# Performance work log

Hardware: AMD Instinct MI355X
Metric: run time of the kernel (lower is better)

The kernel has to match this reference:

```python
"""Hybrid decoder trunk: DEPTH layers of a single pre-norm mixer sub-layer with three parallel
causal token mixers (xLSTM mLSTM, FoX forgetting attention, multi-scale causal pooling), merged by
per-channel sigmoid gates (Griffin-style), followed by one output projection and a residual add.
A final RMSNorm closes the trunk.

Input  x: (BATCH, SEQ, D_MODEL) float32
Output  : (BATCH, SEQ, D_MODEL)
"""
import jax, jax.numpy as jnp
from jax import lax
import numpy as np

D_MODEL = 1024
BATCH = 2
SEQ = 8192
DEPTH = 2

ML_HEADS = 4
ML_WIDTH = D_MODEL
ML_HEAD_DIM = ML_WIDTH // ML_HEADS
ML_CHUNK = 64
CONV_WIDTH = 4
FOX_HEADS = 8
FOX_WIDTH = D_MODEL
FOX_HEAD_DIM = FOX_WIDTH // FOX_HEADS
Q_BLOCK = 128
POOL_GROUPS = 4
POOL_WIDTH = D_MODEL
POOL_GROUP_DIM = POOL_WIDTH // POOL_GROUPS
POOL_WINDOWS = (2, 4, 8, 16)
N_BRANCH = 3
EPS = 1e-6

SPLIT_SIZES = ((ML_WIDTH,) * 5 + (ML_HEADS,) * 2 + (FOX_WIDTH,) * 4 + (FOX_HEADS,)
               + (POOL_WIDTH,) * 2 + (N_BRANCH * D_MODEL,))
N_IN = sum(SPLIT_SIZES)
SPLIT_POINTS = tuple(np.cumsum(SPLIT_SIZES)[:-1].tolist())


def rmsnorm(x, g):
    xf = x.astype(jnp.float32)
    r = lax.rsqrt(jnp.mean(xf * xf, axis=-1, keepdims=True) + EPS)
    return (xf * r).astype(x.dtype) * g


def causal_depthwise_conv(x, w):
    K = w.shape[0]
    S = x.shape[1]
    xp = jnp.pad(x, ((0, 0), (K - 1, 0), (0, 0)))
    out = xp[:, 0:S] * w[0]
    for kk in range(1, K):
        out = out + xp[:, kk:kk + S] * w[kk]
    return out


def mlstm_chunkwise(q, k, v, i_pre, f_pre):
    """Stabilised mLSTM, chunkwise-parallel. q,k,v: (B,S,H,dh); i_pre,f_pre: (B,S,H).
    Returns h: (B,S,H,dh) float32 (before output gate)."""
    B, S, H, dh = q.shape
    L = ML_CHUNK
    nc = S // L
    q = q.astype(jnp.float32) * (dh ** -0.5)
    k = k.astype(jnp.float32)
    v = v.astype(jnp.float32)
    log_f = jax.nn.log_sigmoid(f_pre.astype(jnp.float32))
    i_g = i_pre.astype(jnp.float32)

    def to_chunks(a):
        a = a.reshape((B, nc, L, H) + a.shape[3:])
        return jnp.moveaxis(a, (1, 3), (0, 2))

    tri = jnp.tril(jnp.ones((L, L), dtype=bool))

    def step(carry, inp):
        C, n, m = carry
        qc, kc, vc, ic, fc = inp
        b = jnp.cumsum(fc, axis=-1)
        D = b[..., :, None] - b[..., None, :] + ic[..., None, :]
        D = jnp.where(tri, D, -jnp.inf)
        inter = b + m[..., None]
        m_t = jnp.maximum(inter, jnp.max(D, axis=-1))
        w_inter = jnp.exp(inter - m_t)
        P = jnp.exp(D - m_t[..., None]) * jnp.einsum('bhtd,bhsd->bhts', qc, kc)
        num = (w_inter[..., None] * jnp.einsum('bhvk,bhtk->bhtv', C, qc)
               + jnp.einsum('bhts,bhsv->bhtv', P, vc))
        den = w_inter * jnp.einsum('bhk,bhtk->bht', n, qc) + jnp.sum(P, axis=-1)
        h = num / jnp.maximum(jnp.abs(den), jnp.exp(-m_t))[..., None]
        bL = b[..., -1]
        dec = bL[..., None] - b + ic
        m_new = jnp.maximum(bL + m, jnp.max(dec, axis=-1))
        w_s = jnp.exp(dec - m_new[..., None])
        w_old = jnp.exp(bL + m - m_new)
        C_new = w_old[..., None, None] * C + jnp.einsum('bhsv,bhsk->bhvk', vc * w_s[..., None], kc)
        n_new = w_old[..., None] * n + jnp.einsum('bhs,bhsk->bhk', w_s, kc)
        return (C_new, n_new, m_new), h

    init = (jnp.zeros((B, H, dh, dh), jnp.float32),
            jnp.zeros((B, H, dh), jnp.float32),
            jnp.zeros((B, H), jnp.float32))
    _, hs = lax.scan(step, init, (to_chunks(q), to_chunks(k), to_chunks(v),
                                  to_chunks(i_g), to_chunks(log_f)))
    hs = jnp.moveaxis(hs, (0, 2), (1, 3))
    return hs.reshape(B, S, H, dh)


def forgetting_attention(q, k, v, f_pre):
    """FoX causal softmax attention with cumulative log-forget bias, swept in 128-query blocks.
    q,k,v: (B,S,H,dh); f_pre: (B,S,H). Returns (B,S,H,dh)."""
    B, S, H, dh = q.shape
    scale = dh ** -0.5
    q = jnp.moveaxis(q, 2, 1)
    k = jnp.moveaxis(k, 2, 1)
    v = jnp.moveaxis(v, 2, 1)
    F = jnp.moveaxis(jnp.cumsum(jax.nn.log_sigmoid(f_pre.astype(jnp.float32)), axis=1), 2, 1)
    k_pos = jnp.arange(S)

    def block(i):
        start = i * Q_BLOCK
        qb = lax.dynamic_slice_in_dim(q, start, Q_BLOCK, axis=2)
        Fb = lax.dynamic_slice_in_dim(F, start, Q_BLOCK, axis=2)
        s = (jnp.einsum('bhqd,bhkd->bhqk', qb, k).astype(jnp.float32) * scale
             + Fb[..., :, None] - F[..., None, :])
        q_pos = start + jnp.arange(Q_BLOCK)
        s = jnp.where(k_pos[None, :] <= q_pos[:, None], s, -jnp.inf)
        p = jax.nn.softmax(s, axis=-1).astype(v.dtype)
        return jnp.einsum('bhqk,bhkd->bhqd', p, v)

    out = lax.map(block, jnp.arange(S // Q_BLOCK))
    out = jnp.moveaxis(out, 0, 2).reshape(B, H, S, dh)
    return jnp.moveaxis(out, 1, 2)


def multiscale_pool(u, pool_w, pool_scale):
    """Causal multi-scale pooling: group g averages a trailing window POOL_WINDOWS[g]
    (cumulative-sum form) minus the token itself, then a per-group linear map and a
    per-channel scale. u: (B,S,POOL_WIDTH)."""
    B, S, W = u.shape
    uf = u.astype(jnp.float32)
    cs = jnp.concatenate([jnp.zeros((B, 1, W), jnp.float32), jnp.cumsum(uf, axis=1)], axis=1)
    cs = cs.reshape(B, S + 1, POOL_GROUPS, POOL_GROUP_DIM)
    ug = uf.reshape(B, S, POOL_GROUPS, POOL_GROUP_DIM)
    t = jnp.arange(S)[:, None]
    win = jnp.array(POOL_WINDOWS, dtype=jnp.int32)[None, :]
    lo = jnp.maximum(t + 1 - win, 0)
    g_idx = jnp.arange(POOL_GROUPS)[None, :]
    win_sum = cs[:, 1:] - cs[:, lo, g_idx]
    cnt = jnp.minimum(t + 1, win).astype(jnp.float32)
    d = win_sum / cnt[None, :, :, None] - ug
    y = jnp.einsum('bsgc,gcd->bsgd', d, pool_w.astype(jnp.float32)).reshape(B, S, W)
    return (y * pool_scale).astype(u.dtype)


def hybrid_layer(x, norm_g, w_in, conv_w, ml_bi, ml_bf, ml_norm_g, fox_bf,
                 pool_w, pool_scale, w_branch, w_out):
    B, S, _ = x.shape
    h = rmsnorm(x, norm_g)
    proj = jnp.einsum('bsd,dn->bsn', h, w_in)
    (aq, ak, av, ao, az, ai, af, bq, bk, bv, bz, bf, cu, cz, gates) = jnp.split(proj, SPLIT_POINTS, axis=-1)

    qk = jax.nn.silu(causal_depthwise_conv(jnp.concatenate([aq, ak], axis=-1), conv_w))
    aq, ak = jnp.split(qk, 2, axis=-1)
    hA = mlstm_chunkwise(aq.reshape(B, S, ML_HEADS, ML_HEAD_DIM),
                         ak.reshape(B, S, ML_HEADS, ML_HEAD_DIM),
                         av.reshape(B, S, ML_HEADS, ML_HEAD_DIM),
                         ai + ml_bi, af + ml_bf)
    hA = hA * lax.rsqrt(jnp.mean(hA * hA, axis=-1, keepdims=True) + EPS)
    yA = (hA.reshape(B, S, ML_WIDTH).astype(x.dtype) * ml_norm_g
          * jax.nn.sigmoid(ao) * jax.nn.silu(az))

    hB = forgetting_attention(bq.reshape(B, S, FOX_HEADS, FOX_HEAD_DIM),
                              bk.reshape(B, S, FOX_HEADS, FOX_HEAD_DIM),
                              bv.reshape(B, S, FOX_HEADS, FOX_HEAD_DIM),
                              bf + fox_bf)
    yB = hB.reshape(B, S, FOX_WIDTH) * jax.nn.silu(bz)

    yC = multiscale_pool(cu, pool_w, pool_scale) * jax.nn.silu(cz)

    ys = jnp.stack([yA, yB, yC], axis=2)
    yb = jnp.einsum('bsnw,nwd->bsnd', ys, w_branch)
    g = jax.nn.sigmoid(gates.reshape(B, S, N_BRANCH, D_MODEL))
    merged = jnp.sum(g * yb, axis=2)
    return x + jnp.einsum('bsd,de->bse', merged, w_out)


def setup_inputs(seed: int = 0) -> dict:
    key = jax.random.key(seed)
    ks = jax.random.split(key, 16)
    f32 = jnp.float32
    nrm = lambda k, shape: jax.random.normal(k, shape, f32)
    x = nrm(ks[0], (BATCH, SEQ, D_MODEL))
    norm_g = 1.0 + 0.02 * nrm(ks[1], (DEPTH, D_MODEL))
    w_in = nrm(ks[2], (DEPTH, D_MODEL, N_IN)) * D_MODEL ** -0.5
    conv_w = nrm(ks[3], (DEPTH, CONV_WIDTH, 2 * ML_WIDTH)) * CONV_WIDTH ** -0.5
    ml_bi = 0.1 * nrm(ks[4], (DEPTH, ML_HEADS))
    ml_bf = jnp.linspace(3.0, 6.0, ML_HEADS, dtype=f32)[None, :] + 0.1 * nrm(ks[5], (DEPTH, ML_HEADS))
    ml_norm_g = 1.0 + 0.02 * nrm(ks[6], (DEPTH, ML_WIDTH))
    fox_bf = jnp.linspace(0.0, 4.0, FOX_HEADS, dtype=f32)[None, :] + 0.1 * nrm(ks[7], (DEPTH, FOX_HEADS))
    pool_w = nrm(ks[8], (DEPTH, POOL_GROUPS, POOL_GROUP_DIM, POOL_GROUP_DIM)) * POOL_GROUP_DIM ** -0.5
    pool_scale = 1.0 + 0.02 * nrm(ks[9], (DEPTH, POOL_WIDTH))
    w_branch = nrm(ks[10], (DEPTH, N_BRANCH, ML_WIDTH, D_MODEL)) * ML_WIDTH ** -0.5
    w_out = nrm(ks[11], (DEPTH, D_MODEL, D_MODEL)) * D_MODEL ** -0.5
    final_g = 1.0 + 0.02 * nrm(ks[12], (D_MODEL,))
    return {"x": x, "norm_g": norm_g, "w_in": w_in, "conv_w": conv_w, "ml_bi": ml_bi,
            "ml_bf": ml_bf, "ml_norm_g": ml_norm_g, "fox_bf": fox_bf, "pool_w": pool_w,
            "pool_scale": pool_scale, "w_branch": w_branch, "w_out": w_out, "final_g": final_g}


def reference(x, norm_g, w_in, conv_w, ml_bi, ml_bf, ml_norm_g, fox_bf,
              pool_w, pool_scale, w_branch, w_out, final_g):
    for l in range(DEPTH):
        x = hybrid_layer(x, norm_g[l], w_in[l], conv_w[l], ml_bi[l], ml_bf[l], ml_norm_g[l],
                         fox_bf[l], pool_w[l], pool_scale[l], w_branch[l], w_out[l])
    return rmsnorm(x, final_g)
```

## Files before the change

### kernel.hip

```cpp
#include <hip/hip_runtime.h>
#include <hip/hip_cooperative_groups.h>
#include <cstdio>
#include <cstdint>
namespace cg = cooperative_groups;

#ifndef MK_MULTI
#define MK_MULTI 0
#endif

namespace pg8 {
#define PG8_LAS __attribute__((address_space(3)))
typedef unsigned short bf16_t;
typedef short bf16x8 __attribute__((ext_vector_type(8)));
typedef float f32x4 __attribute__((ext_vector_type(4)));
typedef unsigned u32x4 __attribute__((ext_vector_type(4)));
constexpr int BM = 256, BK = 64, HALF = 128, HTB = HALF * BK * 2  , STAGE_BYTES = 8 * HTB, NXCD = 8, WGM = 8;

__host__ __device__ __forceinline__ int lds_byte(int r, int c) { const int st = (r >> 4) * 2 + (c >> 5), rr = r & 15, cc = c & 31, ob = rr * 64 + cc * 2; return st * 1024 + (ob ^ (((ob >> 9) & 1) << 5)); }
__host__ __device__ __forceinline__ void stage_rc(int b, int& R, int& C) { const int st = b / 1024, sb = b % 1024, swz = sb ^ (((sb >> 9) & 1) << 5); R = (st >> 1) * 16 + swz / 64; C = (st & 1) * 32 + (swz % 64) / 2; }
__host__ __device__ __forceinline__ int perm32(int rho) { const int n = rho >> 4, i = rho & 15; return 8 * (i >> 2) + 4 * n + (i & 3); }

struct Unit { int pm, pn, z; };
struct Gemm { const bf16_t* A; const bf16_t* Bt; int lda, ldb, K; };

// ... 96 lines not shown
            for (int b = 0; b < 2; ++b)
#pragma unroll
                for (int m = 0; m < 4; ++m)
#pragma unroll
                    for (int n = 0; n < 2; ++n) acc[a][b][m][n] = (f32x4){0.f, 0.f, 0.f, 0.f};
        cur = nxt; cA = nA; cB = nB; ++ui;
        if constexpr (ALIGN_EPI) { if (wr == 1) PG8_BAR; }
    }
    PG8_WAIT_V(0);
    if constexpr (!ALIGN_EPI) { if (wr == 0) PG8_BAR; }
    PG8_BAR;
    if constexpr (Epi::AFTER_DRAIN) { E.fused(acc, cur, wr, wc, fr, fq, lds, wid, lane); S.done(cur); }
#undef PG8_SA
#undef PG8_SB
#undef PG8_STAGE
#undef PG8_LDA
#undef PG8_LDB
#undef PG8_MMA
#undef PG8_WAIT_V
#undef PG8_WAIT_L
#undef PG8_BAR
#undef PG8_SCHED
}
}

#ifndef PG8_SP2
#define PG8_SP2 true
#endif
#ifndef PG8_ALIGN
#define PG8_ALIGN true
#endif

using pg8::bf16_t; using pg8::bf16x8; using pg8::f32x4; using pg8::u32x4;
typedef float f32x16 __attribute__((ext_vector_type(16)));
typedef unsigned u32x2 __attribute__((ext_vector_type(2)));
#define LAS __attribute__((address_space(3)))

constexpr int M = 16384, S = 8192, D = 1024, NIN = 14352;
constexpr size_t PLANE = (size_t)M * D * 2;
constexpr float EPS = 1e-6f, LOG2E = 1.4426950408889634f;
constexpr size_t MiB = 1048576;
constexpr size_t OFF_WT1 = 12 * PLANE, OFF_WT1B = OFF_WT1 + 18 * MiB, OFF_WT2 = OFF_WT1B + 10 * MiB, OFF_WT3 = OFF_WT2 + 6 * MiB,
    OFF_HALO = OFF_WT3 + 2 * MiB, OFF_GATES = OFF_HALO + 3 * MiB, OFF_A2 = OFF_GATES + MiB, OFF_M2 = OFF_A2 + 262144, OFF_EM = OFF_M2 + 262144,
    OFF_WK = OFF_EM + 262144, OFF_F2 = OFF_WK + 262144, OFF_MP2 = OFF_F2 + 524288, OFF_NST = OFF_MP2 + 4096, OFF_KN2 = OFF_NST + 65536, OFF_QCTR = OFF_KN2 + 256, OFF_END = OFF_QCTR + 256;
constexpr size_t OFF_CST = OFF_WT1;
constexpr int LDS_BYTES = 143360;
constexpr int NPH = 21;
#ifndef ATTNMASK
#define ATTNMASK 3
#endif
#ifndef PROBE_RPT
#define PROBE_RPT 0
#endif
#ifndef PROBE_DRYMASK
#define PROBE_DRYMASK 3
#endif
#ifndef PHMASK
#define PHMASK 0x7ff
#endif

struct Args { const float* in[13]; float* out; unsigned char* ws; int ph_lo, ph_hi, dry, pad; };

__device__ __forceinline__ float bf2f(unsigned b) { return __uint_as_float(b << 16); }
__device__ __forceinline__ float bflo(unsigned w) { return __uint_as_float(w << 16); }
__device__ __forceinline__ float bfhi(unsigned w) { return __uint_as_float(w & 0xffff0000u); }
__device__ __forceinline__ unsigned pk2(float lo, float hi) { return pg8::cvt_pk_bf16(lo, hi); }
__device__ __forceinline__ float wave_sum(float v) {
#pragma unroll
    for (int o = 32; o; o >>= 1) v += __shfl_xor(v, o);
    return v; }
__device__ __forceinline__ float sigm(float x) { return 1.f / (1.f + __expf(-x)); }
__device__ __forceinline__ float silu(float x) { return x / (1.f + __expf(-x)); }
__device__ __forceinline__ float logsig(float x) { return fminf(x, 0.f) - log1pf(expf(-fabsf(x))); }
__device__ __forceinline__ int crow(int r, int hi) { return (r & 3) + 8 * (r >> 2) + 4 * hi; }

struct SchedStd {
    int nM, nN, nwg, G, c, lda, ldb;
    __device__ void init(int nM_, int nN_, int G_, int c_, int lda_, int ldb_) { nM = nM_; nN = nN_; nwg = nM * nN; G = G_; c = c_; lda = lda_; ldb = ldb_; }
    __device__ bool next(int i, pg8::Unit& u) const {
        const long L = (long)i * G + c; if (L >= nwg) return false;
        int wgid = (int)L; { const int q = nwg / 8, r = nwg % 8, xcd = wgid % 8, off = wgid / 8; wgid = (xcd < r ? xcd * (q + 1) : r * (q + 1) + (xcd - r) * q) + off; }
        const int nig = 8 * nN, gid = wgid / nig, fm = gid * 8, gsz = (nM - fm) < 8 ? (nM - fm) : 8;
        u.pm = fm + ((wgid % nig) % gsz); u.pn = (wgid % nig) / gsz; u.z = 0; return true;
    }
    __device__ __forceinline__ size_t a_off(const pg8::Unit& u) const { return (size_t)u.pm * 256 * lda * 2; }
    __device__ __forceinline__ size_t b_off(const pg8::Unit& u) const { return (size_t)u.pn * 256 * ldb * 2; }
    __device__ __forceinline__ void a_ready(const pg8::Unit&) const {}
    __device__ __forceinline__ void done(const pg8::Unit&) const {}
};
struct SchedG2 {
    int G, c;
    __device__ bool next(int i, pg8::Unit& u) const {
        const int t = (i / 3) * G + c; if (t >= 256) return false;
        const int x = t & 7, q = t >> 3; u.pm = x * 8 + (q >> 2); u.pn = q & 3; u.z = i % 3; return true;
    }
    __device__ __forceinline__ size_t a_off(const pg8::Unit& u) const { return (size_t)u.z * PLANE + (size_t)u.pm * 256 * 1024 * 2; }
    __device__ __forceinline__ size_t b_off(const pg8::Unit& u) const { return ((size_t)u.z * 1024 + (size_t)u.pn * 256) * 1024 * 2; }
    __device__ __forceinline__ void a_ready(const pg8::Unit&) const {}
    __device__ __forceinline__ void done(const pg8::Unit&) const {}
};
struct SchedA1 {
    int G, c;
    __device__ bool next(int i, pg8::Unit& u) const { const int L = i * G + c; if (L >= 128) return false; u.pm = 0; u.pn = 0; u.z = L; return true; }
    __device__ __forceinline__ size_t a_off(const pg8::Unit& u) const { const int bh = u.z >> 4, ch = u.z & 15; return ((size_t)((bh >> 2) * 1024 + (bh & 3) * 256) * 8192 + (size_t)ch * 512) * 2; }
    __device__ __forceinline__ size_t b_off(const pg8::Unit& u) const { return a_off(u); }
    __device__ __forceinline__ void a_ready(const pg8::Unit&) const {}
    __device__ __forceinline__ void done(const pg8::Unit&) const {}
};

struct EpiG1 {
    static constexpr bool PERM = true, AFTER_DRAIN = false;
    unsigned char* ws;
    __device__ __forceinline__ void operator()(const f32x4 (&acc)[2][2][4][2], const pg8::Unit& u, int wr, int wc, int fr, int fq) const {
        asm volatile("" : "+v"(fr), "+v"(fq));
        const int p9 = u.pn >> 2;
        const int dpl = (p9 < 2) ? p9 : p9 + 1;
        bf16_t* base = (bf16_t*)(ws + (size_t)dpl * PLANE);
        bf16_t* halo = (bf16_t*)(ws + OFF_HALO);
        const int cc0 = (u.pn & 3) * 256 + wc * 32 + 8 * fq;
        const int row0 = u.pm * 256 + wr * 64 + fr;
        const bool transposed = (p9 == 4 || p9 == 8), hal = (p9 == 2 || p9 == 3);
        const float sc = (p9 == 6) ? (0.08838834764831845f * LOG2E) : 1.f;
#pragma unroll
        for (int ai = 0; ai < 2; ++ai)
#pragma unroll
// ... 138 lines not shown
            const int it = base + q, id = it >> 8, nt = (it & 255) >> 4, kt = it & 15;
            bf16_t* dst;
            if (id < 9)       dst = (bf16_t*)(ws + OFF_WT1) + (size_t)(id * 1024 + nt * 64) * 1024 + kt * 64;
            else if (id < 13) { const int qq = id - 9; const int prow = (qq == 0) ? 0 : qq + 1; dst = (bf16_t*)(ws + OFF_WT1B) + (size_t)(prow * 1024 + nt * 64) * 1024 + kt * 64; }
            else if (id < 16) { const int n = id - 13; dst = (bf16_t*)(ws + OFF_WT2) + (size_t)(n * 1024 + nt * 64) * 1024 + kt * 64; }
            else              dst = (bf16_t*)(ws + OFF_WT3) + (size_t)(nt * 64) * 1024 + kt * 64;
            const int n = tid >> 3, kc = tid & 7; float v[8];
#pragma unroll
            for (int j = 0; j < 8; ++j) v[j] = scr[q * 4160 + (kc * 8 + j) * 65 + n];
            u32x4 w; w.x = pk2(v[0], v[1]); w.y = pk2(v[2], v[3]); w.z = pk2(v[4], v[5]); w.w = pk2(v[6], v[7]);
            *(u32x4*)(dst + (size_t)n * 1024 + kc * 8) = w;
        }
        __syncthreads();
    }
    for (int it = blockIdx.x; it < 256; it += gridDim.x) {
        const int g = it >> 6, kt = (it & 63) >> 2, dt = it & 3;
        LAS float* As = scr; LAS float* Bs = scr + 64 * 65;
        float acc[8];
#pragma unroll
        for (int j = 0; j < 8; ++j) acc[j] = 0.f;
        for (int cc = 0; cc < 4; ++cc) {
#pragma unroll
            for (int i = 0; i < 2; ++i) { const int r = (tid >> 4) + 32 * i, c4 = tid & 15;
                const f32x4 va = *(const f32x4*)(w_in + (size_t)(kt * 64 + r) * NIN + 9232 + g * 256 + cc * 64 + c4 * 4);
                As[r * 65 + c4 * 4 + 0] = va[0]; As[r * 65 + c4 * 4 + 1] = va[1]; As[r * 65 + c4 * 4 + 2] = va[2]; As[r * 65 + c4 * 4 + 3] = va[3];
                const f32x4 vb = *(const f32x4*)(pool_w + (size_t)(g * 256 + cc * 64 + r) * 256 + dt * 64 + c4 * 4);
                Bs[r * 64 + c4 * 4 + 0] = vb[0]; Bs[r * 64 + c4 * 4 + 1] = vb[1]; Bs[r * 64 + c4 * 4 + 2] = vb[2]; Bs[r * 64 + c4 * 4 + 3] = vb[3]; }
            __syncthreads();
            const int d = tid & 63, kg = tid >> 6;
            for (int c = 0; c < 64; ++c) { const float bv = Bs[c * 64 + d];
#pragma unroll
                for (int j = 0; j < 8; ++j) acc[j] += As[(kg * 8 + j) * 65 + c] * bv; }
            __syncthreads();
        }
        const int d = tid & 63, kg = tid >> 6;
        const float sc = pool_s[g * 256 + dt * 64 + d];
        u32x4 w; w.x = pk2(acc[0] * sc, acc[1] * sc); w.y = pk2(acc[2] * sc, acc[3] * sc); w.z = pk2(acc[4] * sc, acc[5] * sc); w.w = pk2(acc[6] * sc, acc[7] * sc);
        *(u32x4*)((bf16_t*)(ws + OFF_WT1B) + (size_t)(1024 + g * 256 + dt * 64 + d) * 1024 + kt * 64 + kg * 8) = w;
    }
    if (blockIdx.x == 0 && tid < 16) { ((unsigned*)(ws + OFF_KN2))[tid] = 0u; ((unsigned*)(ws + OFF_QCTR))[tid] = 0u; }
    LAS float* gw = (LAS float*)lds;
    __syncthreads();
    for (int e = tid; e < 16 * 1024; e += 512) { const int c = e & 15, k = e >> 4; const int col = (c < 8) ? 5120 + c : 9224 + (c - 8); gw[c * 1024 + k] = w_in[(size_t)k * NIN + col]; }
    __syncthreads();
    {
        const float* xin = (l == 0) ? a.in[0] : a.out;
        const float* ng = a.in[1] + (size_t)l * D;
        bf16_t* hb = (bf16_t*)(ws + 10 * PLANE);
        float* gates = (float*)(ws + OFF_GATES);
        const int wid = tid >> 6, lane = tid & 63;
        f32x4 gg[4];
#pragma unroll
        for (int j = 0; j < 4; ++j) gg[j] = *(const f32x4*)(ng + j * 256 + lane * 4);
        for (int row0 = blockIdx.x * 8 + wid; row0 < M; row0 += gridDim.x * 16) {
            const int row1 = row0 + gridDim.x * 8;
            f32x4 xa[2][4];
#pragma unroll
            for (int j = 0; j < 4; ++j) { xa[0][j] = *(const f32x4*)(xin + (size_t)row0 * D + j * 256 + lane * 4); xa[1][j] = (row1 < M) ? *(const f32x4*)(xin + (size_t)row1 * D + j * 256 + lane * 4) : (f32x4){0.f, 0.f, 0.f, 0.f}; }
#pragma unroll
            for (int rr = 0; rr < 2; ++rr) {
                const int row = rr ? row1 : row0;
                if (row >= M) continue;
                f32x4 xv[4]; float ss = 0.f;
#pragma unroll
                for (int j = 0; j < 4; ++j) { xv[j] = xa[rr][j]; ss += xv[j][0] * xv[j][0] + xv[j][1] * xv[j][1] + xv[j][2] * xv[j][2] + xv[j][3] * xv[j][3]; }
                ss = wave_sum(ss);
                const float r = rsqrtf(ss * (1.f / 1024.f) + EPS);
#pragma unroll
                for (int j = 0; j < 4; ++j) { xv[j] = (xv[j] * r) * gg[j]; u32x2 w; w.x = pk2(xv[j][0], xv[j][1]); w.y = pk2(xv[j][2], xv[j][3]); *(u32x2*)(hb + (size_t)row * D + j * 256 + lane * 4) = w; }
                float ga[16];
#pragma unroll
                for (int c = 0; c < 16; ++c) { float s = 0.f;
#pragma unroll
                    for (int j = 0; j < 4; ++j) { const f32x4 wv = *(const LAS f32x4*)(gw + c * 1024 + j * 256 + lane * 4); s += xv[j][0] * wv[0] + xv[j][1] * wv[1] + xv[j][2] * wv[2] + xv[j][3] * wv[3]; }
                    ga[c] = s; }
                float b8[8], b4[4], b2[2], b1;
#pragma unroll
                for (int i = 0; i < 8; ++i) { const bool hi_ = (lane & 32) != 0; const float send = hi_ ? ga[i] : ga[i + 8], keep = hi_ ? ga[i + 8] : ga[i]; b8[i] = keep + __shfl_xor(send, 32); }
#pragma unroll
                for (int i = 0; i < 4; ++i) { const bool hi_ = (lane & 16) != 0; const float send = hi_ ? b8[i] : b8[i + 4], keep = hi_ ? b8[i + 4] : b8[i]; b4[i] = keep + __shfl_xor(send, 16); }
#pragma unroll
                for (int i = 0; i < 2; ++i) { const bool hi_ = (lane & 8) != 0; const float send = hi_ ? b4[i] : b4[i + 2], keep = hi_ ? b4[i + 2] : b4[i]; b2[i] = keep + __shfl_xor(send, 8); }
                { const bool hi_ = (lane & 4) != 0; const float send = hi_ ? b2[0] : b2[1], keep = hi_ ? b2[1] : b2[0]; b1 = keep + __shfl_xor(send, 4); }
                b1 += __shfl_xor(b1, 2); b1 += __shfl_xor(b1, 1);
                if ((lane & 3) == 0) gates[(size_t)row * 16 + ((lane >> 2) & 15)] = b1;
            }
        }
    }
    __syncthreads();
}

__device__ __forceinline__ float block_excl_scan_add(float tot, LAS float* sm, int tid) {
    const int lane = tid & 63, wid = tid >> 6; float x = tot;
#pragma unroll
    for (int o = 1; o < 64; o <<= 1) { const float v = __shfl_up(x, o); if (lane >= o) x += v; }
    __syncthreads();
    if (lane == 63) sm[wid] = x;
    __syncthreads();
    float base = 0.f;
    for (int w = 0; w < wid; ++w) base += sm[w];
    return base + x - tot;
}
__device__ __forceinline__ float block_excl_scan_max(float tot, LAS float* sm, int tid) {
    const int lane = tid & 63, wid = tid >> 6; float x = tot;
#pragma unroll
    for (int o = 1; o < 64; o <<= 1) { const float v = __shfl_up(x, o); if (lane >= o) x = fmaxf(x, v); }
    __syncthreads();
    if (lane == 63) sm[wid] = x;
    __syncthreads();
    float base = -INFINITY;
    for (int w = 0; w < wid; ++w) base = fmaxf(base, sm[w]);
    const float prev = __shfl_up(x, 1);
    return fmaxf(base, lane ? prev : -INFINITY);
}
// ... 1 lines not shown
    unsigned char* ws = a.ws; const float* gates = (const float*)(ws + OFF_GATES);
    LAS float* sm = (LAS float*)lds;
    LAS float* Fs = sm + 64; LAS float* As = Fs + 8192; LAS float* Ms = As + 8192;
    const int bx = blockIdx.x;
    if (bx < 8) {
        const int b = bx >> 2, h = bx & 3; const float bi = a.in[4][l * 4 + h], bfv = a.in[5][l * 4 + h];
        float run = 0.f;
#pragma unroll 2
        for (int i = 0; i < 16; ++i) { const size_t row = (size_t)b * S + tid * 16 + i; run += logsig(gates[row * 16 + 4 + h] + bfv); Fs[tid * 16 + i] = run; }
        const float pre = block_excl_scan_add(run, sm, tid);
        float mx = -INFINITY;
#pragma unroll 2
        for (int i = 0; i < 16; ++i) { const size_t row = (size_t)b * S + tid * 16 + i; const float F = Fs[tid * 16 + i] + pre; const float av = gates[row * 16 + h] + bi - F;
            Fs[tid * 16 + i] = F; As[tid * 16 + i] = av; mx = fmaxf(mx, av); }
        const float pm = block_excl_scan_max(mx, sm + 16, tid);
        float Mrun = fmaxf(pm, 0.f);
#pragma unroll 2
        for (int i = 0; i < 16; ++i) { Mrun = fmaxf(Mrun, As[tid * 16 + i]); Ms[tid * 16 + i] = Mrun; }
        __syncthreads();
        if ((tid & 31) == 31) sm[32 + (tid >> 5)] = Mrun;
        __syncthreads();
        const float Mend = sm[32 + (tid >> 5)];
        float* A2 = (float*)(ws + OFF_A2) + (size_t)bx * S + tid * 16; float* M2 = (float*)(ws + OFF_M2) + (size_t)bx * S + tid * 16;
        float* EM = (float*)(ws + OFF_EM) + (size_t)bx * S + tid * 16; float* WK = (float*)(ws + OFF_WK) + (size_t)bx * S + tid * 16;
#pragma unroll 2
        for (int i = 0; i < 16; ++i) { const float av = As[tid * 16 + i], Mv = Ms[tid * 16 + i], F = Fs[tid * 16 + i];
            A2[i] = av * LOG2E; M2[i] = Mv * LOG2E; EM[i] = expf(-(F + Mv)); WK[i] = expf(av - Mend); }
        float* MP = (float*)(ws + OFF_MP2) + bx * 32;
        if (tid == 0) MP[0] = 0.f;
        if (tid < 16) MP[tid + 1] = sm[32 + tid] * LOG2E;
        __syncthreads();
    } else if (bx < 24) {
        const int bh = bx - 8, b = bh >> 3, h = bh & 7; const float bfv = a.in[7][l * 8 + h];
        float run = 0.f;
#pragma unroll 2
        for (int i = 0; i < 16; ++i) { const size_t row = (size_t)b * S + tid * 16 + i; run += logsig(gates[row * 16 + 8 + h] + bfv); Fs[tid * 16 + i] = run; }
        const float pre = block_excl_scan_add(run, sm, tid);
        float* F2 = (float*)(ws + OFF_F2) + (size_t)bh * S + tid * 16;
#pragma unroll 2
        for (int i = 0; i < 16; ++i) F2[i] = (Fs[tid * 16 + i] + pre) * LOG2E;
        __syncthreads();
    }
}

__device__ __forceinline__ void phase_conv(const Args& a, int l, LAS unsigned char* lds, int tid) {
    const bool dry = PROBE_RPT ? (a.dry != 0) : false;
    unsigned char* ws = a.ws;
    const float* cw = a.in[3] + (size_t)l * 4 * 2048;
    const bf16_t* halo = (const bf16_t*)(ws + OFF_HALO);
    const float* WK = (const float*)(ws + OFF_WK);
    LAS float* raw = (LAS float*)lds;
    LAS float* tb = raw + 67 * 65 + 3;
    const int r = tid >> 3, c8 = (tid & 7) * 8;
    u32x4 pv = (u32x4){0u, 0u, 0u, 0u}, ph = (u32x4){0u, 0u, 0u, 0u};
    auto issue = [&](int it) {
        const int tt = it >> 5, cs = it & 31;
        const bf16_t* pl = (const bf16_t*)(ws + (size_t)((cs >= 16) ? 4 : 3) * PLANE);
        pv = *(const u32x4*)(pl + (size_t)(tt * 64 + r) * 1024 + (cs & 15) * 64 + c8);
        if (tid < 24 && (tt & 127) != 0) ph = *(const u32x4*)(halo + ((size_t)(tt - 1) * 3 + (tid >> 3)) * 2048 + cs * 64 + c8);
        else ph = (u32x4){0u, 0u, 0u, 0u};
    };
    if (blockIdx.x < 256 * 32) issue(blockIdx.x);
    for (int it = blockIdx.x; it < 256 * 32; it += gridDim.x) {
        const int tt = it >> 5, cs = it & 31;
        const bool isk = cs >= 16;
        bf16_t* pl = (bf16_t*)(ws + (size_t)(isk ? 4 : 3) * PLANE);
        const int c0 = (cs & 15) * 64;
        { const u32x4 v = pv; LAS float* d = raw + (r + 3) * 65 + c8;
          d[0] = bflo(v.x); d[1] = bfhi(v.x); d[2] = bflo(v.y); d[3] = bfhi(v.y); d[4] = bflo(v.z); d[5] = bfhi(v.z); d[6] = bflo(v.w); d[7] = bfhi(v.w); }
        if (tid < 24) { const u32x4 v = ph; LAS float* d = raw + (tid >> 3) * 65 + c8;
            d[0] = bflo(v.x); d[1] = bfhi(v.x); d[2] = bflo(v.y); d[3] = bfhi(v.y); d[4] = bflo(v.z); d[5] = bfhi(v.z); d[6] = bflo(v.w); d[7] = bfhi(v.w); }
        __syncthreads();
        if (it + (int)gridDim.x < 256 * 32) issue(it + gridDim.x);
        float o[8];
        { const int gc = cs * 64 + c8;
#pragma unroll
          for (int j = 0; j < 8; ++j) { float s = 0.f;
#pragma unroll
              for (int kk = 0; kk < 4; ++kk) s += cw[kk * 2048 + gc + j] * raw[(r + kk) * 65 + c8 + j];
              o[j] = silu(s); } }
        if (!isk) {
#pragma unroll
            for (int j = 0; j < 8; ++j) o[j] *= 0.0625f;
        }
        { u32x4 w; w.x = pk2(o[0], o[1]); w.y = pk2(o[2], o[3]); w.z = pk2(o[4], o[5]); w.w = pk2(o[6], o[7]);
          if (!dry) *(u32x4*)(pl + (size_t)(tt * 64 + r) * 1024 + c0 + c8) = w; }
        if (isk) {
            const int b = tt >> 7, t0 = (tt & 127) * 64, hh = c0 >> 8;
            const float wk = WK[(size_t)(b * 4 + hh) * S + t0 + r];
#pragma unroll
            for (int j = 0; j < 8; ++j) tb[(c8 + j) * 65 + r] = o[j] * wk;
            __syncthreads();
            const int c = tid >> 3, t8 = (tid & 7) * 8;
            float v[8];
#pragma unroll
            for (int j = 0; j < 8; ++j) v[j] = tb[c * 65 + t8 + j];
            u32x4 w; w.x = pk2(v[0], v[1]); w.y = pk2(v[2], v[3]); w.z = pk2(v[4], v[5]); w.w = pk2(v[6], v[7]);
            if (!dry) *(u32x4*)((bf16_t*)(ws + 11 * PLANE) + (size_t)(b * 1024 + c0 + c) * 8192 + t0 + t8) = w;
        }
        __syncthreads();
    }
    {
        LAS unsigned* smx = (LAS unsigned*)lds;
        if (tid < 16) smx[tid] = 0u;
        __syncthreads();
        const int wid = tid >> 6, lane = tid & 63;
        const bf16_t* bk = (const bf16_t*)(ws + 8 * PLANE);
        float m0 = 0.f, m1 = 0.f;
        for (int rowb_ = blockIdx.x * 8 + wid; rowb_ < M; rowb_ += gridDim.x * 32) {
          u32x4 kv[4][2];
#pragma unroll
          for (int u = 0; u < 4; ++u) { const int row = rowb_ + u * gridDim.x * 8; if (row < M) { kv[u][0] = *(const u32x4*)(bk + (size_t)row * 1024 + lane * 16); kv[u][1] = *(const u32x4*)(bk + (size_t)row * 1024 + lane * 16 + 8); } else { kv[u][0] = (u32x4){0u,0u,0u,0u}; kv[u][1] = (u32x4){0u,0u,0u,0u}; } }
#pragma unroll
          for (int u = 0; u < 4; ++u) {
            const int row = rowb_ + u * gridDim.x * 8; if (row >= M) continue;
            const u32x4 v0 = kv[u][0], v1 = kv[u][1];
            float s = bflo(v0.x) * bflo(v0.x) + bfhi(v0.x) * bfhi(v0.x) + bflo(v0.y) * bflo(v0.y) + bfhi(v0.y) * bfhi(v0.y) + bflo(v0.z) * bflo(v0.z) + bfhi(v0.z) * bfhi(v0.z) + bflo(v0.w) * bflo(v0.w) + bfhi(v0.w) * bfhi(v0.w)
                    + bflo(v1.x) * bflo(v1.x) + bfhi(v1.x) * bfhi(v1.x) + bflo(v1.y) * bflo(v1.y) + bfhi(v1.y) * bfhi(v1.y) + bflo(v1.z) * bflo(v1.z) + bfhi(v1.z) * bfhi(v1.z) + bflo(v1.w) * bflo(v1.w) + bfhi(v1.w) * bfhi(v1.w);
            s += __shfl_xor(s, 1); s += __shfl_xor(s, 2); s += __shfl_xor(s, 4);
            if (row < S) m0 = fmaxf(m0, s); else m1 = fmaxf(m1, s);
          }
        }
        if ((lane & 7) == 0) { __hip_atomic_fetch_max((unsigned*)(smx + (lane >> 3)), __float_as_uint(m0), __ATOMIC_RELAXED, __HIP_MEMORY_SCOPE_WORKGROUP); __hip_atomic_fetch_max((unsigned*)(smx + 8 + (lane >> 3)), __float_as_uint(m1), __ATOMIC_RELAXED, __HIP_MEMORY_SCOPE_WORKGROUP); }
        __syncthreads();
        if (tid < 16) __hip_atomic_fetch_max((unsigned*)(ws + OFF_KN2) + tid, smx[tid], __ATOMIC_RELAXED, __HIP_MEMORY_SCOPE_AGENT);
        __syncthreads();
    }
}

__device__ __forceinline__ void phase_statescan(const Args& a, int tid) {
    const bool dry = PROBE_RPT ? (a.dry != 0) : false;
    unsigned char* ws = a.ws;
// ... 90 lines not shown
#pragma unroll
        for (int i = 0; i < VCH; ++i) { const int q = tid + i * 512, r = q >> 3, cc = q & 7; LAS unsigned char* vp = bufp + KBYTES + r * VP + (cc >> 1) * 32 + (cc & 1) * 8;
            *(LAS u32x2*)vp = (u32x2){vreg[i].x, vreg[i].y}; *(LAS u32x2*)(vp + 16) = (u32x2){vreg[i].z, vreg[i].w}; }
        if (tid < 64) ((LAS float*)(bufp + KBYTES + VBYTES))[tid] = breg;
    };
    if (MODE) {
        const int ch = qb >> 2; j0 = ch * 8; j1 = qb * 2 + 1;
        M2t = ((const float*)(ws + OFF_M2))[(size_t)bh * S + tq];
        const bf16_t* Cb = (const bf16_t*)(ws + OFF_CST) + (size_t)(bh * 16 + ch) * 65536;
        if (tid < 32) ((LAS u32x4*)red)[tid] = *(const u32x4*)((const bf16_t*)(ws + OFF_NST) + (size_t)(bh * 16 + ch) * 256 + tid * 8);
#pragma unroll 1
        for (int half = 0; half < 2; ++half)
#pragma unroll
        for (int cl = 0; cl < 2; ++cl) {
            const int ci = half * 2 + cl;
#pragma unroll
            for (int i = 0; i < KCH; ++i) { const int q = tid + i * 512, r = q >> 5, cc = q & 31; kreg[i] = *(const u32x4*)(Cb + (size_t)(ci * 64 + r) * 256 + cc * 8); }
            __syncthreads();
#pragma unroll
            for (int i = 0; i < KCH; ++i) { const int q = tid + i * 512, r = q >> 5, cc = q & 31; *(LAS u32x4*)(lds + r * KP + cc * 16) = kreg[i]; }
            __syncthreads();
            if (vh == half) {
#pragma unroll
                for (int vbl = 0; vbl < 2; ++vbl)
#pragma unroll
                    for (int ks = 0; ks < KS; ++ks) { const bf16x8 af = *(const LAS bf16x8*)(lds + (vbl * 32 + l32) * KP + (ks * 16 + hi * 8) * 2); O[cl * 2 + vbl] = MFMA32(af, QF(ks), O[cl * 2 + vbl]); }
            }
        }
        float nq = 0.f;
#pragma unroll
        for (int ks = 0; ks < KS; ++ks) { const bf16x8 qv = QF(ks); const u32x4 nv = *(const LAS u32x4*)((LAS unsigned char*)red + (ks * 16 + hi * 8) * 2);
            nq += bf2f((unsigned short)qv[0]) * bflo(nv.x) + bf2f((unsigned short)qv[1]) * bfhi(nv.x) + bf2f((unsigned short)qv[2]) * bflo(nv.y) + bf2f((unsigned short)qv[3]) * bfhi(nv.y)
                + bf2f((unsigned short)qv[4]) * bflo(nv.z) + bf2f((unsigned short)qv[5]) * bfhi(nv.z) + bf2f((unsigned short)qv[6]) * bflo(nv.w) + bf2f((unsigned short)qv[7]) * bfhi(nv.w); }
        nq += __shfl_xor(nq, 32);
        const float winter = EXP2RAW(((const float*)(ws + OFF_MP2))[bh * 32 + ch] - M2t);
#pragma unroll
        for (int vb = 0; vb < 4; ++vb)
#pragma unroll
            for (int i = 0; i < 16; ++i) O[vb][i] *= winter;
        den_inter = winter * nq;
    }
    float Bt = 0.f;
    if (!MODE) {
        float qs = 0.f;
#pragma unroll
        for (int ks = 0; ks < (MODE ? 1 : KS); ++ks)
#pragma unroll
            for (int e = 0; e < 8; ++e) { const float f = bf2f((unsigned short)qf[ks][e]); qs += f * f; }
        qs += __shfl_xor(qs, 32);
        const float kn2 = __uint_as_float(((const unsigned*)(ws + OFF_KN2))[bh]);
        Bt = sqrtf(qs * kn2) * 1.01f + rowb;
    }
    const int ntile = j1 - j0 + 1;
    gload(MODE ? j0 : j1);
    __syncthreads();
    lwrite(lds);
    __syncthreads();
    if (!MODE && ntile > 1) gload(j1 - 1);
    for (int jt = 0; jt < ntile; ++jt) {
        const int j = MODE ? (j0 + jt) : (j1 - jt);
        LAS unsigned char* cur = lds + (MODE ? 0 : (jt & 1) * BUF);
        LAS unsigned char* Ks = cur; LAS unsigned char* Vs = cur + KBYTES; LAS float* biasK = (LAS float*)(cur + KBYTES + VBYTES);
        if (j * 64 <= q0 + 31) {
            bf16x8 pb[2][2];
            const bool diag = (j * 64 + 63 > q0);
            if (MODE) {
                float ls = 0.f;
#pragma unroll
                for (int kb = 0; kb < 2; ++kb) {
                    f32x16 s1;
#pragma unroll
                    for (int i = 0; i < 16; ++i) s1[i] = 0.f;
                    int zo = 0; asm volatile("" : "+v"(zo));
                    const LAS unsigned char* qrow = Qs + (rg * 32 + l32) * KP + hi * 16 + zo;
#pragma unroll
                    for (int ks = 0; ks < KS; ++ks) { const bf16x8 af = *(const LAS bf16x8*)(Ks + (kb * 32 + l32) * KP + (ks * 16 + hi * 8) * 2); s1 = MFMA32(af, *(const LAS bf16x8*)(qrow + ks * 32), s1); }
#pragma unroll
                    for (int i4 = 0; i4 < 4; ++i4) { const f32x4 bk = *(const LAS f32x4*)(biasK + kb * 32 + 8 * i4 + 4 * hi);
#pragma unroll
                        for (int r = 0; r < 4; ++r) { const int i = i4 * 4 + r; const int key = j * 64 + kb * 32 + 8 * i4 + 4 * hi + r;
                            float w = EXP2RAW(bk[r] - M2t); if (diag && key > tq) w = 0.f;
                            const float p = s1[i] * w; s1[i] = p; ls += p; } }
#pragma unroll
                    for (int jj = 0; jj < 2; ++jj) {
                        u32x4 w; w.x = pk2(s1[8 * jj + 0], s1[8 * jj + 1]); w.y = pk2(s1[8 * jj + 2], s1[8 * jj + 3]);
                        w.z = pk2(s1[8 * jj + 4], s1[8 * jj + 5]); w.w = pk2(s1[8 * jj + 6], s1[8 * jj + 7]);
                        pb[kb][jj] = __builtin_bit_cast(bf16x8, w);
                    }
                }
                l_run += ls;
            } else {
                f32x16 s[2];
#pragma unroll
                for (int kb = 0; kb < 2; ++kb) {
#pragma unroll
                    for (int i4 = 0; i4 < 4; ++i4) { const f32x4 bk = *(const LAS f32x4*)(biasK + kb * 32 + 8 * i4 + 4 * hi);
#pragma unroll
                        for (int r = 0; r < 4; ++r) s[kb][i4 * 4 + r] = rowb - bk[r]; }
#pragma unroll
                    for (int ks = 0; ks < KS; ++ks) { const bf16x8 af = *(const LAS bf16x8*)(Ks + (kb * 32 + l32) * KP + (ks * 16 + hi * 8) * 2); s[kb] = MFMA32(af, qf[MODE ? 0 : ks], s[kb]); }
                }
                if (diag) {
#pragma unroll
                    for (int kb = 0; kb < 2; ++kb)
#pragma unroll
                        for (int i = 0; i < 16; ++i) { const int key = j * 64 + kb * 32 + crow(i, hi); if (key > tq) s[kb][i] = -INFINITY; }
                }
                float mx = -INFINITY;
#pragma unroll
                for (int kb = 0; kb < 2; ++kb)
#pragma unroll
                    for (int i = 0; i < 16; ++i) mx = fmaxf(mx, s[kb][i]);
                mx = fmaxf(mx, __shfl_xor(mx, 32));
                const float m_new = fmaxf(m_run, mx);
                const float alpha = EXP2RAW(m_run - m_new);
                float ls = 0.f;
#pragma unroll
                for (int kb = 0; kb < 2; ++kb)
#pragma unroll
                    for (int i = 0; i < 16; ++i) { const float p = EXP2RAW(s[kb][i] - m_new); s[kb][i] = p; ls += p; }
                l_run = l_run * alpha + ls; m_run = m_new;
                if (__ballot(alpha != 1.f) != 0ull) {
#pragma unroll
                    for (int vb = 0; vb < 4; ++vb)
#pragma unroll
                        for (int i = 0; i < 16; ++i) O[vb][i] *= alpha;
                }
#pragma unroll
                for (int kb = 0; kb < 2; ++kb)
#pragma unroll
                    for (int jj = 0; jj < 2; ++jj) {
                        u32x4 w; w.x = pk2(s[kb][8 * jj + 0], s[kb][8 * jj + 1]); w.y = pk2(s[kb][8 * jj + 2], s[kb][8 * jj + 3]);
                        w.z = pk2(s[kb][8 * jj + 4], s[kb][8 * jj + 5]); w.w = pk2(s[kb][8 * jj + 6], s[kb][8 * jj + 7]);
                        pb[kb][jj] = __builtin_bit_cast(bf16x8, w);
                    }
            }
#pragma unroll
            for (int vb = 0; vb < 4; ++vb)
#pragma unroll
                for (int kb = 0; kb < 2; ++kb)
#pragma unroll
                    for (int jj = 0; jj < 2; ++jj) {
                        const bf16x8 af = *(const LAS bf16x8*)(Vs + (vh * 128 + vb * 32 + l32) * VP + (kb * 2 + jj) * 32 + hi * 16);
                        O[vb] = MFMA32(af, pb[kb][jj], O[vb]);
                    }
        }
        if (jt + 1 < ntile) {
            if (!MODE) {
                const float fk_last = biasG[(j - 1) * 64 + 63];
                const bool need = !((Bt - fk_last) - m_run < -160.f);
                const unsigned long long bal = __ballot(need);
                if (lane == 0) flags[wid] = (bal != 0ull) ? 1 : 0;
                lwrite(lds + ((jt + 1) & 1) * BUF);
                __syncthreads();
                const int any = flags[0] | flags[1] | flags[2] | flags[3] | flags[4] | flags[5] | flags[6] | flags[7];
                if (!any) break;
                if (jt + 2 < ntile) gload(j - 2);
            } else {
                gload(j + 1);
                __syncthreads();
                lwrite(lds);
                __syncthreads();
            }
        }
    }
    const size_t rowoff = (size_t)(b * S + tq) * 1024;
    if (!MODE) {
        const float lt = l_run + __shfl_xor(l_run, 32);
        const float inv = 1.f / lt;
        bf16_t* bz = (bf16_t*)(ws + 1 * PLANE) + rowoff + h * 128;
#pragma unroll
        for (int vb = 0; vb < 4; ++vb)
#pragma unroll
            for (int i4 = 0; i4 < 4; ++i4) {
                bf16_t* p = bz + vb * 32 + 8 * i4 + 4 * hi;
                const u32x2 z = *(const u32x2*)p;
                u32x2 w; w.x = pk2(O[vb][i4 * 4 + 0] * inv * silu(bflo(z.x)), O[vb][i4 * 4 + 1] * inv * silu(bfhi(z.x)));
                w.y = pk2(O[vb][i4 * 4 + 2] * inv * silu(bflo(z.y)), O[vb][i4 * 4 + 3] * inv * silu(bfhi(z.y)));
                if (!dry) *(u32x2*)p = w;
            }
    } else {
        const float den = l_run + __shfl_xor(l_run, 32) + den_inter;
        const float em = ((const float*)(ws + OFF_EM))[(size_t)bh * S + tq];
        const float invd = 1.f / fmaxf(fabsf(den), em);
        float ssq = 0.f;
#pragma unroll
        for (int vb = 0; vb < 4; ++vb)
#pragma unroll
            for (int i = 0; i < 16; ++i) { O[vb][i] *= invd; ssq += O[vb][i] * O[vb][i]; }
        ssq += __shfl_xor(ssq, 32);
        if (hi == 0) red[(vh * 4 + rg) * 32 + l32] = ssq;
        __syncthreads();
        const float tot = red[rg * 32 + l32] + red[(4 + rg) * 32 + l32];
        const float rs = rsqrtf(tot * (1.f / 256.f) + EPS);
        const float* ng = a.in[6] + (size_t)l * D + h * 256 + vh * 128;
        bf16_t* az = (bf16_t*)(ws) + rowoff + h * 256 + vh * 128;
        const bf16_t* ao = (const bf16_t*)(ws + 6 * PLANE) + rowoff + h * 256 + vh * 128;
#pragma unroll
        for (int vb = 0; vb < 4; ++vb)
#pragma unroll
            for (int i4 = 0; i4 < 4; ++i4) {
                const int v = vb * 32 + 8 * i4 + 4 * hi;
                const u32x2 z = *(const u32x2*)(az + v), o = *(const u32x2*)(ao + v);
                const f32x4 g = *(const f32x4*)(ng + v);
                u32x2 w;
                w.x = pk2(O[vb][i4 * 4 + 0] * rs * g[0] * sigm(bflo(o.x)) * silu(bflo(z.x)), O[vb][i4 * 4 + 1] * rs * g[1] * sigm(bfhi(o.x)) * silu(bfhi(z.x)));
                w.y = pk2(O[vb][i4 * 4 + 2] * rs * g[2] * sigm(bflo(o.y)) * silu(bflo(z.y)), O[vb][i4 * 4 + 3] * rs * g[3] * sigm(bfhi(o.y)) * silu(bfhi(z.y)));
                if (!dry) *(u32x2*)(az + v) = w;
            }
    }
#undef QF
}

__device__ __forceinline__ void phase_attn(const Args& a, int l, LAS unsigned char* lds, int tid, const bool dry = false) {
    LAS int* slot = (LAS int*)(lds + LDS_BYTES - 16);
    unsigned* ctr = (unsigned*)(a.ws + OFF_QCTR) + (dry ? 2 : 0);
    if ((ATTNMASK & 1) && (!dry || (PROBE_DRYMASK & 1))) {
        for (;;) {
            __syncthreads();
            if (tid == 0) *slot = (int)__hip_atomic_fetch_add(ctr, 1u, __ATOMIC_RELAXED, __HIP_MEMORY_SCOPE_AGENT);
            __syncthreads();
            const int idx = *slot;
            if (idx >= 512) break;
            const int h = 7 - (idx >> 6), r = idx & 63;
            attn_unit<0>(a, l, r & 1, h, 31 - (r >> 1), lds, tid, dry);
        }
    }
    __syncthreads();
    if ((ATTNMASK & 2) && (!dry || (PROBE_DRYMASK & 2))) {
        int t2 = tid; asm volatile("" : "+v"(t2));
        for (;;) {
            __syncthreads();
            if (t2 == 0) *slot = (int)__hip_atomic_fetch_add(ctr + 1, 1u, __ATOMIC_RELAXED, __HIP_MEMORY_SCOPE_AGENT);
            __syncthreads();
            const int idx = *slot;
            if (idx >= 512) break;
            const int qm = 3 - (idx >> 7), r = idx & 127, bh = r & 7, ch = r >> 3;
            attn_unit<1>(a, l, bh >> 2, bh & 3, ch * 4 + qm, lds, t2, dry);
        }
    }
    __syncthreads();
}

__device__ __forceinline__ void phase_pool(const Args& a, int tid) {
    const bool dry = PROBE_RPT ? (a.dry != 0) : false;
    unsigned char* ws = a.ws;
    const bf16_t* cu = (const bf16_t*)(ws + 3 * PLANE); bf16_t* cz = (bf16_t*)(ws + 2 * PLANE);
    for (int idx = blockIdx.x * 512 + tid; idx < (M / 4) * 128; idx += gridDim.x * 512) {
        const int r0 = (idx >> 7) * 4, c = (idx & 127) * 8, g = c >> 8, W = 2 << g, t0 = r0 & 8191;
        u32x4 xv[19], zv[4];
#pragma unroll
        for (int i = 0; i < 19; ++i) { const int dt = i - 15; xv[i] = (dt >= 1 - W && t0 + dt >= 0) ? *(const u32x4*)(cu + (size_t)(r0 + dt) * 1024 + c) : (u32x4){0u, 0u, 0u, 0u}; }
#pragma unroll
        for (int q = 0; q < 4; ++q) zv[q] = *(const u32x4*)(cz + (size_t)(r0 + q) * 1024 + c);
#pragma unroll
        for (int q = 0; q < 4; ++q) {
            const int t = t0 + q, cnt = (t + 1 < W) ? t + 1 : W;
            float s[8];
#pragma unroll
            for (int j = 0; j < 8; ++j) s[j] = 0.f;
#pragma unroll
            for (int k = 0; k < 16; ++k) { if (k < cnt) { const u32x4 v = xv[15 + q - k];
                s[0] += bflo(v.x); s[1] += bfhi(v.x); s[2] += bflo(v.y); s[3] += bfhi(v.y); s[4] += bflo(v.z); s[5] += bfhi(v.z); s[6] += bflo(v.w); s[7] += bfhi(v.w); } }
            const float ic = 1.f / (float)cnt;
            const u32x4 cv = xv[15 + q], z = zv[q];
            const float cur[8] = {bflo(cv.x), bfhi(cv.x), bflo(cv.y), bfhi(cv.y), bflo(cv.z), bfhi(cv.z), bflo(cv.w), bfhi(cv.w)};
            const float zf[8] = {bflo(z.x), bfhi(z.x), bflo(z.y), bfhi(z.y), bflo(z.z), bfhi(z.z), bflo(z.w), bfhi(z.w)};
            float o[8];
#pragma unroll
            for (int j = 0; j < 8; ++j) o[j] = (s[j] * ic - cur[j]) * silu(zf[j]);
            u32x4 w; w.x = pk2(o[0], o[1]); w.y = pk2(o[2], o[3]); w.z = pk2(o[4], o[5]); w.w = pk2(o[6], o[7]);
            if (!dry) *(u32x4*)(cz + (size_t)(r0 + q) * 1024 + c) = w;
        }
    }
}

__device__ __forceinline__ void phase_final(const Args& a, int tid) {
    const float* fg = a.in[12]; float* out = a.out;
    const int wid = tid >> 6, lane = tid & 63;
    f32x4 gg[4];
#pragma unroll
    for (int j = 0; j < 4; ++j) gg[j] = *(const f32x4*)(fg + j * 256 + lane * 4);
    for (int row = blockIdx.x * 8 + wid; row < M; row += gridDim.x * 8) {
        f32x4 xv[4]; float ss = 0.f;
#pragma unroll
        for (int j = 0; j < 4; ++j) { xv[j] = *(const f32x4*)(out + (size_t)row * D + j * 256 + lane * 4); ss += xv[j][0] * xv[j][0] + xv[j][1] * xv[j][1] + xv[j][2] * xv[j][2] + xv[j][3] * xv[j][3]; }
        ss = wave_sum(ss);
        const float r = rsqrtf(ss * (1.f / 1024.f) + EPS);
#pragma unroll
        for (int j = 0; j < 4; ++j) *(f32x4*)(out + (size_t)row * D + j * 256 + lane * 4) = (xv[j] * r) * gg[j];
    }
}

__global__ void __launch_bounds__(512) mega(Args a0) {
    extern __shared__ __attribute__((aligned(16))) unsigned char lds_raw[];
    LAS unsigned char* lds = (LAS unsigned char*)lds_raw;
    for (int ph = a0.ph_lo; ph < a0.ph_hi; ++ph) {
        Args a = a0; asm volatile("" : "+s"(a.ws), "+s"(a.out));
        unsigned char* ws = a.ws; int G = gridDim.x, cb = blockIdx.x; asm volatile("" : "+s"(G), "+s"(cb));
        int tid = threadIdx.x; asm volatile("" : "+v"(tid));
        const int l = ph / 10, k = (ph == 20) ? 10 : ph % 10;
        if (k == 0 && (PHMASK & 1)) phase_prep(a, l, lds, tid);
        else if (k == 1 && (PHMASK >> 1 & 1)) {
            phase_scans(a, l, lds, tid);
            pg8::Gemm g{(const bf16_t*)(ws + 10 * PLANE), (const bf16_t*)(ws + OFF_WT1), 1024, 1024, 1024};
            SchedStd Sd; Sd.init(64, 36, G, cb, 1024, 1024);
            EpiG1 E{ws};
            pg8::gemm_phase<EpiG1, SchedStd, true, true>(lds, g, Sd, E, tid);
        }
        else if (k == 2 && (PHMASK >> 2 & 1)) phase_conv(a, l, lds, tid);
        else if (k == 3 && (PHMASK >> 3 & 1)) {
            pg8::Gemm g{(const bf16_t*)(ws + 5 * PLANE), (const bf16_t*)(ws + 11 * PLANE), 8192, 8192, 512};
            SchedA1 Sd{G, cb};
            EpiPlain E{(bf16_t*)(ws + OFF_CST), 256, (size_t)65536, 0};
            pg8::gemm_phase<EpiPlain, SchedA1, true, true>(lds, g, Sd, E, tid);
        }
        else if (k == 4 && (PHMASK >> 4 & 1)) phase_statescan(a, tid);
        else if (k == 5 && (PHMASK >> 5 & 1)) phase_attn(a, l, lds, tid, PROBE_RPT ? (a.dry != 0) : false);
// ... 54 lines not shown
```

Baseline: 2.820 ms.

## Use fast exp2/rcp intrinsics, widen row batching, and prefetch conv weights and prune bias

Replaces expf-based sigmoid and SiLU with hardware exp2 and reciprocal intrinsics. The RMSNorm/gate phase now loads four rows per wave iteration instead of two, and the pooling phase handles eight rows per thread so the window loads overlap more. Conv weights are held in registers when the grid size is a multiple of 32. The attention prune bias value is prefetched alongside the next tile load. Together these aim to cut transcendental cost, memory latency and redundant loads, at the price of more register pressure and slightly less accurate sigmoid.

```diff
diff --git a/kernel.hip b/kernel.hip
--- a/kernel.hip
+++ b/kernel.hip
@@ -172,6 +172,9 @@
 #ifndef PROBE_RPT
 #define PROBE_RPT 0
 #endif
+#ifndef PROBE_NOPRUNE
+#define PROBE_NOPRUNE 0
+#endif
 #ifndef PROBE_DRYMASK
 #define PROBE_DRYMASK 3
 #endif
@@ -189,8 +192,8 @@
 #pragma unroll
     for (int o = 32; o; o >>= 1) v += __shfl_xor(v, o);
     return v; }
-__device__ __forceinline__ float sigm(float x) { return 1.f / (1.f + __expf(-x)); }
-__device__ __forceinline__ float silu(float x) { return x / (1.f + __expf(-x)); }
+__device__ __forceinline__ float sigm(float x) { return __builtin_amdgcn_rcpf(1.f + __builtin_amdgcn_exp2f(-1.4426950408889634f * x)); }
+__device__ __forceinline__ float silu(float x) { return x * __builtin_amdgcn_rcpf(1.f + __builtin_amdgcn_exp2f(-1.4426950408889634f * x)); }
 __device__ __forceinline__ float logsig(float x) { return fminf(x, 0.f) - log1pf(expf(-fabsf(x))); }
 __device__ __forceinline__ int crow(int r, int hi) { return (r & 3) + 8 * (r >> 2) + 4 * hi; }
 
@@ -435,14 +438,15 @@
         f32x4 gg[4];
 #pragma unroll
         for (int j = 0; j < 4; ++j) gg[j] = *(const f32x4*)(ng + j * 256 + lane * 4);
-        for (int row0 = blockIdx.x * 8 + wid; row0 < M; row0 += gridDim.x * 16) {
-            const int row1 = row0 + gridDim.x * 8;
-            f32x4 xa[2][4];
-#pragma unroll
-            for (int j = 0; j < 4; ++j) { xa[0][j] = *(const f32x4*)(xin + (size_t)row0 * D + j * 256 + lane * 4); xa[1][j] = (row1 < M) ? *(const f32x4*)(xin + (size_t)row1 * D + j * 256 + lane * 4) : (f32x4){0.f, 0.f, 0.f, 0.f}; }
-#pragma unroll
-            for (int rr = 0; rr < 2; ++rr) {
-                const int row = rr ? row1 : row0;
+        for (int row0 = blockIdx.x * 8 + wid; row0 < M; row0 += gridDim.x * 32) {
+            f32x4 xa[4][4];
+#pragma unroll
+            for (int rr = 0; rr < 4; ++rr)
+#pragma unroll
+                for (int j = 0; j < 4; ++j) { const int rw = row0 + rr * gridDim.x * 8; xa[rr][j] = (rw < M) ? *(const f32x4*)(xin + (size_t)rw * D + j * 256 + lane * 4) : (f32x4){0.f, 0.f, 0.f, 0.f}; }
+#pragma unroll
+            for (int rr = 0; rr < 4; ++rr) {
+                const int row = row0 + rr * gridDim.x * 8;
                 if (row >= M) continue;
                 f32x4 xv[4]; float ss = 0.f;
 #pragma unroll
@@ -550,6 +554,14 @@
     LAS float* raw = (LAS float*)lds;
     LAS float* tb = raw + 67 * 65 + 3;
     const int r = tid >> 3, c8 = (tid & 7) * 8;
+    const int NIT = 256 * 32;
+    float cwr[4][8];
+    { const int cs0 = blockIdx.x & 31;
+#pragma unroll
+      for (int kk = 0; kk < 4; ++kk)
+#pragma unroll
+          for (int j = 0; j < 8; ++j) cwr[kk][j] = cw[kk * 2048 + cs0 * 64 + c8 + j]; }
+    const bool cw_fixed = (gridDim.x & 31) == 0;
     u32x4 pv = (u32x4){0u, 0u, 0u, 0u}, ph = (u32x4){0u, 0u, 0u, 0u};
     auto issue = [&](int it) {
         const int tt = it >> 5, cs = it & 31;
@@ -575,7 +587,7 @@
 #pragma unroll
           for (int j = 0; j < 8; ++j) { float s = 0.f;
 #pragma unroll
-              for (int kk = 0; kk < 4; ++kk) s += cw[kk * 2048 + gc + j] * raw[(r + kk) * 65 + c8 + j];
+              for (int kk = 0; kk < 4; ++kk) s += (cw_fixed ? cwr[kk][j] : cw[kk * 2048 + gc + j]) * raw[(r + kk) * 65 + c8 + j];
               o[j] = silu(s); } }
         if (!isk) {
 #pragma unroll
@@ -772,6 +784,7 @@
         Bt = sqrtf(qs * kn2) * 1.01f + rowb;
     }
     const int ntile = j1 - j0 + 1;
+    float fk_pref = (!MODE && ntile > 1) ? biasG[(j1 - 1) * 64 + 63] : 0.f;
     gload(MODE ? j0 : j1);
     __syncthreads();
     lwrite(lds);
@@ -867,15 +880,15 @@
         }
         if (jt + 1 < ntile) {
             if (!MODE) {
-                const float fk_last = biasG[(j - 1) * 64 + 63];
-                const bool need = !((Bt - fk_last) - m_run < -160.f);
+                const float fk_last = fk_pref;
+                const bool need = PROBE_NOPRUNE ? true : !((Bt - fk_last) - m_run < -160.f);
                 const unsigned long long bal = __ballot(need);
                 if (lane == 0) flags[wid] = (bal != 0ull) ? 1 : 0;
                 lwrite(lds + ((jt + 1) & 1) * BUF);
                 __syncthreads();
                 const int any = flags[0] | flags[1] | flags[2] | flags[3] | flags[4] | flags[5] | flags[6] | flags[7];
                 if (!any) break;
-                if (jt + 2 < ntile) gload(j - 2);
+                if (jt + 2 < ntile) { gload(j - 2); fk_pref = biasG[(j - 2) * 64 + 63]; }
             } else {
                 gload(j + 1);
                 __syncthreads();
@@ -966,15 +979,14 @@
     const bool dry = PROBE_RPT ? (a.dry != 0) : false;
     unsigned char* ws = a.ws;
     const bf16_t* cu = (const bf16_t*)(ws + 3 * PLANE); bf16_t* cz = (bf16_t*)(ws + 2 * PLANE);
-    for (int idx = blockIdx.x * 512 + tid; idx < (M / 4) * 128; idx += gridDim.x * 512) {
-        const int r0 = (idx >> 7) * 4, c = (idx & 127) * 8, g = c >> 8, W = 2 << g, t0 = r0 & 8191;
-        u32x4 xv[19], zv[4];
-#pragma unroll
-        for (int i = 0; i < 19; ++i) { const int dt = i - 15; xv[i] = (dt >= 1 - W && t0 + dt >= 0) ? *(const u32x4*)(cu + (size_t)(r0 + dt) * 1024 + c) : (u32x4){0u, 0u, 0u, 0u}; }
-#pragma unroll
-        for (int q = 0; q < 4; ++q) zv[q] = *(const u32x4*)(cz + (size_t)(r0 + q) * 1024 + c);
-#pragma unroll
-        for (int q = 0; q < 4; ++q) {
+    for (int idx = blockIdx.x * 512 + tid; idx < (M / 8) * 128; idx += gridDim.x * 512) {
+        const int r0 = (idx >> 7) * 8, c = (idx & 127) * 8, g = c >> 8, W = 2 << g, t0 = r0 & 8191;
+        u32x4 xv[23];
+#pragma unroll
+        for (int i = 0; i < 23; ++i) { const int dt = i - 15; xv[i] = (dt >= 1 - W && t0 + dt >= 0) ? *(const u32x4*)(cu + (size_t)(r0 + dt) * 1024 + c) : (u32x4){0u, 0u, 0u, 0u}; }
+#pragma unroll
+        for (int q = 0; q < 8; ++q) {
+            const u32x4 z = *(const u32x4*)(cz + (size_t)(r0 + q) * 1024 + c);
             const int t = t0 + q, cnt = (t + 1 < W) ? t + 1 : W;
             float s[8];
 #pragma unroll
@@ -983,7 +995,7 @@
             for (int k = 0; k < 16; ++k) { if (k < cnt) { const u32x4 v = xv[15 + q - k];
                 s[0] += bflo(v.x); s[1] += bfhi(v.x); s[2] += bflo(v.y); s[3] += bfhi(v.y); s[4] += bflo(v.z); s[5] += bfhi(v.z); s[6] += bflo(v.w); s[7] += bfhi(v.w); } }
             const float ic = 1.f / (float)cnt;
-            const u32x4 cv = xv[15 + q], z = zv[q];
+            const u32x4 cv = xv[15 + q];
             const float cur[8] = {bflo(cv.x), bfhi(cv.x), bflo(cv.y), bfhi(cv.y), bflo(cv.z), bfhi(cv.z), bflo(cv.w), bfhi(cv.w)};
             const float zf[8] = {bflo(z.x), bfhi(z.x), bflo(z.y), bfhi(z.y), bflo(z.z), bfhi(z.z), bflo(z.w), bfhi(z.w)};
             float o[8];
```

New measurement: 2.739 ms. -2.9%, faster.
